# Kernel optimization log

Hardware: AMD Instinct MI355X
Metric: run time of the kernel (lower is better)

The kernel has to match this reference:

```python
"""Hybrid bidirectional encoder trunk: DEPTH layers of parallel head groups.

Each layer: sandwich-normalised token-mixing sub-layer, then a sandwich-normalised
SwiGLU channel mixer. The token mixer runs three head groups side by side on the
same RMS-normalised input through ONE combined input projection:
  A) FNet Fourier mixing: real part of the orthonormal 2-D DFT over
     (positions, group channels) for 4 channel groups of 64
  B) gMLP spatial gating: u * (W_s v + b) with a dense 128x128 position-mixing
     matrix per head (4 heads of 64) applied within 128-position chunks
  C) grouped-query attention (8 q heads, 2 kv heads, head_dim 64) with per-head
     RMS-normalised q/k and 2-D axial rotary positions (row = t // GRID_W,
     col = t % GRID_W), bidirectional, swept in 128-query blocks
Group outputs are RMS-normalised per group, scaled by a learned gain,
concatenated and mapped by ONE output projection.

Inputs: x (BATCH, SEQ, D_MODEL) float32 plus per-layer parameters stacked on a
leading DEPTH axis. Output: (BATCH, SEQ, D_MODEL).
"""
import jax, jax.numpy as jnp
from jax import lax

D_MODEL = 1024
BATCH = 8
SEQ = 4096
DEPTH = 2

GRID_W = 64
HEAD_DIM = 64
FNET_GROUPS = 4
FNET_WIDTH = FNET_GROUPS * HEAD_DIM
SGU_HEADS = 4
SGU_WIDTH = SGU_HEADS * HEAD_DIM
SGU_CHUNK = 128
N_Q_HEADS = 8
N_KV_HEADS = 2
Q_PER_KV = N_Q_HEADS // N_KV_HEADS
Q_WIDTH = N_Q_HEADS * HEAD_DIM
KV_WIDTH = N_KV_HEADS * HEAD_DIM
Q_BLOCK = 128
ROPE_THETA = 10000.0
ROPE_FREQS = HEAD_DIM // 4
D_MIX = FNET_WIDTH + SGU_WIDTH + Q_WIDTH
D_IN = FNET_WIDTH + 2 * SGU_WIDTH + Q_WIDTH + 2 * KV_WIDTH
D_FF = -(-8 * D_MODEL // (3 * 256)) * 256
EPS = 1e-6


def rmsnorm(x, g):
    xf = x.astype(jnp.float32)
    y = xf * lax.rsqrt(jnp.mean(xf * xf, axis=-1, keepdims=True) + EPS)
    return (y * g.astype(jnp.float32)).astype(x.dtype)


def layernorm(x, g):
    xf = x.astype(jnp.float32)
    mu = jnp.mean(xf, axis=-1, keepdims=True)
    var = jnp.mean(jnp.square(xf - mu), axis=-1, keepdims=True)
    y = (xf - mu) * lax.rsqrt(var + EPS)
    return (y * g.astype(jnp.float32)).astype(x.dtype)


def fourier_mix(h):
    b, s, _ = h.shape
    hg = h.reshape(b, s, FNET_GROUPS, HEAD_DIM).astype(jnp.float32)
    y = jnp.fft.fft2(hg, axes=(1, 3), norm="ortho").real
    return y.reshape(b, s, FNET_WIDTH).astype(h.dtype)


def spatial_gating(z, w_s, b_s, g_v):
    b, s, _ = z.shape
    z = jax.nn.gelu(z)
    u, v = z[..., :SGU_WIDTH], z[..., SGU_WIDTH:]
    v = layernorm(v, g_v)
    v = v.reshape(b, s // SGU_CHUNK, SGU_CHUNK, SGU_HEADS, HEAD_DIM)
    sv = jnp.einsum('hpq,bnqhc->bnphc', w_s.astype(v.dtype), v) + b_s.T[:, :, None].astype(v.dtype)
    return u * sv.reshape(b, s, SGU_WIDTH)


def axial_rope_tables(s, dtype):
    rows = s // GRID_W
    row = jnp.repeat(jnp.arange(rows), GRID_W).astype(jnp.float32)
    col = jnp.tile(jnp.arange(GRID_W), rows).astype(jnp.float32)
    freqs = ROPE_THETA ** (-jnp.arange(ROPE_FREQS, dtype=jnp.float32) / ROPE_FREQS)
    ang_r = row[:, None] * freqs
    ang_c = col[:, None] * freqs
    return (jnp.cos(ang_r).astype(dtype), jnp.sin(ang_r).astype(dtype),
            jnp.cos(ang_c).astype(dtype), jnp.sin(ang_c).astype(dtype))


def rope_half(x, cos, sin):
    x1, x2 = x[..., :ROPE_FREQS], x[..., ROPE_FREQS:]
    c, sn = cos[:, None, :], sin[:, None, :]
    return jnp.concatenate([x1 * c - x2 * sn, x2 * c + x1 * sn], axis=-1)


def apply_axial_rope(x, tabs):
    cos_r, sin_r, cos_c, sin_c = tabs
    half = HEAD_DIM // 2
    return jnp.concatenate([rope_half(x[..., :half], cos_r, sin_r),
                            rope_half(x[..., half:], cos_c, sin_c)], axis=-1)


def gqa_attention(q, k, v, g_q, g_k, tabs):
    b, s, _ = q.shape
    q = rmsnorm(q.reshape(b, s, N_Q_HEADS, HEAD_DIM), g_q)
    k = rmsnorm(k.reshape(b, s, N_KV_HEADS, HEAD_DIM), g_k)
    v = v.reshape(b, s, N_KV_HEADS, HEAD_DIM)
    q = apply_axial_rope(q, tabs)
    k = apply_axial_rope(k, tabs)
    qb = q.reshape(b, s // Q_BLOCK, Q_BLOCK, N_KV_HEADS, Q_PER_KV, HEAD_DIM).transpose(1, 0, 2, 3, 4, 5)
    scale = HEAD_DIM ** -0.5

    def block(qblk):
        sc = jnp.einsum('bqkgd,bskd->bkgqs', qblk, k).astype(jnp.float32) * scale
        p = jax.nn.softmax(sc, axis=-1).astype(v.dtype)
        return jnp.einsum('bkgqs,bskd->bqkgd', p, v)

    o = lax.map(block, qb)
    return o.transpose(1, 0, 2, 3, 4, 5).reshape(b, s, Q_WIDTH)


def hybrid_mixer(h, w_in, sgu_w, sgu_b, sgu_g, g_q, g_k, g_mix, w_out, tabs):
    z = h @ w_in
    o0 = FNET_WIDTH
    o1 = o0 + 2 * SGU_WIDTH
    o2 = o1 + Q_WIDTH
    o3 = o2 + KV_WIDTH
    y_f = fourier_mix(z[..., :o0])
    y_s = spatial_gating(z[..., o0:o1], sgu_w, sgu_b, sgu_g)
    y_a = gqa_attention(z[..., o1:o2], z[..., o2:o3], z[..., o3:], g_q, g_k, tabs)
    a0 = FNET_WIDTH
    a1 = a0 + SGU_WIDTH
    y = jnp.concatenate([rmsnorm(y_f, g_mix[:a0]),
                         rmsnorm(y_s, g_mix[a0:a1]),
                         rmsnorm(y_a, g_mix[a1:])], axis=-1)
    return y @ w_out


def swiglu(h, w_gate, w_up, w_down):
    return (jax.nn.silu(h @ w_gate) * (h @ w_up)) @ w_down


def setup_inputs(seed: int = 0) -> dict:
    key = jax.random.key(seed)
    ks = jax.random.split(key, 17)
    f32 = jnp.float32

    def gain(k, shape):
        return (1.0 + 0.02 * jax.random.normal(k, shape, f32)).astype(f32)

    def dense(k, shape, fan_in):
        return (jax.random.normal(k, shape, f32) * fan_in ** -0.5).astype(f32)

    return {
        "x": jax.random.normal(ks[0], (BATCH, SEQ, D_MODEL), f32),
        "g_pre_mix": gain(ks[1], (DEPTH, D_MODEL)),
        "w_in": dense(ks[2], (DEPTH, D_MODEL, D_IN), D_MODEL),
        "sgu_w": dense(ks[3], (DEPTH, SGU_HEADS, SGU_CHUNK, SGU_CHUNK), SGU_CHUNK),
        "sgu_b": gain(ks[4], (DEPTH, SGU_HEADS, SGU_CHUNK)),
        "sgu_g": gain(ks[5], (DEPTH, SGU_WIDTH)),
        "g_q": gain(ks[6], (DEPTH, HEAD_DIM)),
        "g_k": gain(ks[7], (DEPTH, HEAD_DIM)),
        "g_mix": gain(ks[8], (DEPTH, D_MIX)),
        "w_out": dense(ks[9], (DEPTH, D_MIX, D_MODEL), D_MIX),
        "g_post_mix": gain(ks[10], (DEPTH, D_MODEL)),
        "g_pre_ffn": gain(ks[11], (DEPTH, D_MODEL)),
        "w_gate": dense(ks[12], (DEPTH, D_MODEL, D_FF), D_MODEL),
        "w_up": dense(ks[13], (DEPTH, D_MODEL, D_FF), D_MODEL),
        "w_down": dense(ks[14], (DEPTH, D_FF, D_MODEL), D_FF),
        "g_post_ffn": gain(ks[15], (DEPTH, D_MODEL)),
    }


def reference(x, g_pre_mix, w_in, sgu_w, sgu_b, sgu_g, g_q, g_k, g_mix, w_out,
              g_post_mix, g_pre_ffn, w_gate, w_up, w_down, g_post_ffn):
    tabs = axial_rope_tables(x.shape[1], x.dtype)
    for l in range(DEPTH):
        h = rmsnorm(x, g_pre_mix[l])
        m = hybrid_mixer(h, w_in[l], sgu_w[l], sgu_b[l], sgu_g[l], g_q[l], g_k[l],
                         g_mix[l], w_out[l], tabs)
        x = x + rmsnorm(m, g_post_mix[l])
        h = rmsnorm(x, g_pre_ffn[l])
        f = swiglu(h, w_gate[l], w_up[l], w_down[l])
        x = x + rmsnorm(f, g_post_ffn[l])
    return x
```

## Files before the change

### kernel.hip

```cpp
#include <hip/hip_runtime.h>
#include <hip/hip_cooperative_groups.h>
#include <hip/hip_bf16.h>
#include <cstdio>
#include <cstdint>
#include <cmath>
namespace cg = cooperative_groups;

#define LAS __attribute__((address_space(3)))
#define GAS __attribute__((address_space(1)))
typedef unsigned short bf16_t;
typedef short bf16x8 __attribute__((ext_vector_type(8)));
typedef float f32x4 __attribute__((ext_vector_type(4)));
typedef float f32x2 __attribute__((ext_vector_type(2)));
typedef unsigned u32x4 __attribute__((ext_vector_type(4)));
typedef unsigned u32x2 __attribute__((ext_vector_type(2)));

constexpr int NB = 8, SEQ = 4096, DM = 1024, MTOK = NB * SEQ, DIN = 1536, DFF = 2816, DEPTH = 2;
constexpr int ZP = 1280;
constexpr int ZC_U = 0, ZC_V = 256, ZC_Q = 512, ZC_K = 1024, ZC_VA = 1152;
constexpr int OP = 512;
constexpr float EPS = 1e-6f;
constexpr int NWAVES = 8, NTHR = 512;

constexpr size_t MiB = 1u << 20;
// ... 336 lines not shown
  #define PIN(x) asm volatile("" : "+v"(x))
  #define MX3(a, b, c) __builtin_fmaxf(__builtin_fmaxf((a), (b)), (c))
  #define GAPA(MF, A0, A1, A2, A3, W0, W1, PW) do { MF; sacc += A0; sacc += A1; sacc += A2; sacc += A3; PIN(sacc); W0; W1; PIN(PW); SBAR(); } while (0)
  #define EX(v) __builtin_amdgcn_exp2f(v)
  #define GAPB(MF, X, B) do { MF; X[B] = EX(X[B]); X[B + 1] = EX(X[B + 1]); X[B + 2] = EX(X[B + 2]); X[B + 3] = EX(X[B + 3]); PIN(X); SBAR(); } while (0)
  #define VRD(i) do { vlo[i] = vtr(vp_ + (((i) >> 2) * 4096 + ((i) & 3) * 1024)); vhi[i] = vtr(vp_ + (((i) >> 2) * 4096 + ((i) & 3) * 1024 + 512)); } while (0)
  #define KRD(G, j) do { if (G) { kload2(kf, kp0 + sl_next, j); SBAR(); } } while (0)
  #define STEP(C0, C1, P0, P1, t, GK, GV, GL) do { SBAR(); \
    const lds_cptr vp_ = vp0 + sl_prev; \
    VRD(0); SBAR(); float sacc = (P0[0] + P0[1]); \
    GAPA(C0 = __builtin_amdgcn_mfma_f32_32x32x16_bf16(kf[0], qr[0], negm, 0, 0, 0), P0[2], P0[3], P0[4], P0[5],     pw0[0] = PKW(P0, 0), pw0[1] = PKW(P0, 2), pw0); \
    VRD(4); SBAR(); GAPA(C1 = __builtin_amdgcn_mfma_f32_32x32x16_bf16(kf[1], qr[0], negm, 0, 0, 0), P0[6], P0[7], P0[8], P0[9],     pw0[2] = PKW(P0, 4), pw0[3] = PKW(P0, 6), pw0); \
    VRD(1); SBAR(); GAPA(C0 = __builtin_amdgcn_mfma_f32_32x32x16_bf16(kf[2], qr[1], C0, 0, 0, 0),   P0[10], P0[11], P0[12], P0[13], pw1[0] = PKW(P0, 8), pw1[1] = PKW(P0, 10), pw1); \
    VRD(5); SBAR(); GAPA(C1 = __builtin_amdgcn_mfma_f32_32x32x16_bf16(kf[3], qr[1], C1, 0, 0, 0),   P0[14], P0[15], P1[0], P1[1],   pw1[2] = PKW(P0, 12), pw1[3] = PKW(P0, 14), pw1); \
    VRD(2); SBAR(); GAPA(C0 = __builtin_amdgcn_mfma_f32_32x32x16_bf16(kf[4], qr[2], C0, 0, 0, 0),   P1[2], P1[3], P1[4], P1[5],     pw2[0] = PKW(P1, 0), pw2[1] = PKW(P1, 2), pw2); \
    VRD(6); SBAR(); GAPA(C1 = __builtin_amdgcn_mfma_f32_32x32x16_bf16(kf[5], qr[2], C1, 0, 0, 0),   P1[6], P1[7], P1[8], P1[9],     pw2[2] = PKW(P1, 4), pw2[3] = PKW(P1, 6), pw2); \
    VRD(3); SBAR(); GAPA(C0 = __builtin_amdgcn_mfma_f32_32x32x16_bf16(kf[6], qr[3], C0, 0, 0, 0),   P1[10], P1[11], P1[12], P1[13], pw3[0] = PKW(P1, 8), pw3[1] = PKW(P1, 10), pw3); \
    VRD(7); SBAR(); GAPA(C1 = __builtin_amdgcn_mfma_f32_32x32x16_bf16(kf[7], qr[3], C1, 0, 0, 0),   P1[14], P1[15], 0.f, 0.f,       pw3[2] = PKW(P1, 12), pw3[3] = PKW(P1, 14), pw3); \
    l_reg += sacc; \
    if (GK) { DMA_K((t) + 3, sl_cur); } if (GV) { DMA_V((t) + 1, sl_next); } \
    { float a = MX3(C0[0], C0[1], C1[0]), b = MX3(C0[2], C0[3], C1[1]); a = MX3(a, C1[2], C1[3]); \
      _Pragma("unroll") for (int r = 4; r < 16; r += 4) { a = MX3(a, C0[r], C0[r + 1]); b = MX3(b, C0[r + 2], C0[r + 3]); a = MX3(a, C1[r], C1[r + 1]); b = MX3(b, C1[r + 2], C1[r + 3]); } \
      float rm = __builtin_fmaxf(a, b); { auto rr = __builtin_amdgcn_permlane32_swap(__float_as_uint(rm), __float_as_uint(rm), false, false); rm = __builtin_fmaxf(__uint_as_float(rr[0]), __uint_as_float(rr[1])); } \
      resc = false; \
      if (__builtin_expect(__any(rm > (float)THRL), 0)) { const float dl = __builtin_fmaxf(rm, 0.f); mhat += dl; \
        _Pragma("unroll") for (int r = 0; r < 16; ++r) { C0[r] -= dl; C1[r] -= dl; } \
        _Pragma("unroll") for (int r = 0; r < 16; ++r) negm[r] = -mhat; asm volatile("" : "+v"(negm)); \
        const float f = __builtin_amdgcn_exp2f(-dl); l_reg *= f; if (hi == 0) wsf[r32] = f; resc = true; } } \
    SBAR(); \
    GAPB(o[0] = __builtin_amdgcn_mfma_f32_32x32x16_bf16(PAF(0), VFR(0), o[0], 0, 0, 0), C0, 0); \
    GAPB(o[1] = __builtin_amdgcn_mfma_f32_32x32x16_bf16(PAF(0), VFR(4), o[1], 0, 0, 0), C0, 4); \
    KRD(GL, 0); GAPB(o[0] = __builtin_amdgcn_mfma_f32_32x32x16_bf16(PAF(1), VFR(1), o[0], 0, 0, 0), C0, 8); \
    KRD(GL, 1); GAPB(o[1] = __builtin_amdgcn_mfma_f32_32x32x16_bf16(PAF(1), VFR(5), o[1], 0, 0, 0), C0, 12); \
    KRD(GL, 2); GAPB(o[0] = __builtin_amdgcn_mfma_f32_32x32x16_bf16(PAF(2), VFR(2), o[0], 0, 0, 0), C1, 0); \
    KRD(GL, 3); GAPB(o[1] = __builtin_amdgcn_mfma_f32_32x32x16_bf16(PAF(2), VFR(6), o[1], 0, 0, 0), C1, 4); \
    GAPB(o[0] = __builtin_amdgcn_mfma_f32_32x32x16_bf16(PAF(3), VFR(3), o[0], 0, 0, 0), C1, 8); \
    GAPB(o[1] = __builtin_amdgcn_mfma_f32_32x32x16_bf16(PAF(3), VFR(7), o[1], 0, 0, 0), C1, 12); \
    } while (0)
  int t = 1;
  for (; t + 5 < NT; t += 2) {
    STEP(pB0, pB1, pA0, pA1, t, true, true, true);     WAIT_BAR(2); RESC(); ROT();
    STEP(pA0, pA1, pB0, pB1, t + 1, true, true, true); WAIT_BAR(2); RESC(); ROT();
  }
  #define ENDW(tt) do { if ((tt) + 3 < NT) { WAIT_BAR(2); } else if ((tt) + 2 < NT) { WAIT_BAR(1); } else { WAIT_BAR(0); } } while (0)
  for (; t + 1 < NT; t += 2) {
    STEP(pB0, pB1, pA0, pA1, t, (t + 3 < NT), (t + 1 < NT), (t + 1 < NT));         ENDW(t);     RESC(); ROT();
    STEP(pA0, pA1, pB0, pB1, t + 1, (t + 4 < NT), (t + 2 < NT), (t + 2 < NT));     ENDW(t + 1); RESC(); ROT();
  }
  STEP(pB0, pB1, pA0, pA1, NT - 1, false, false, false); RESC();
  { float sacc = pB0[0] + pB0[1]; _Pragma("unroll") for (int r = 2; r < 16; ++r) sacc += pB0[r]; _Pragma("unroll") for (int r = 0; r < 16; ++r) sacc += pB1[r]; l_reg += sacc;
    pw0 = (u32x4){PKW(pB0, 0), PKW(pB0, 2), PKW(pB0, 4), PKW(pB0, 6)}; pw1 = (u32x4){PKW(pB0, 8), PKW(pB0, 10), PKW(pB0, 12), PKW(pB0, 14)}; pw2 = (u32x4){PKW(pB1, 0), PKW(pB1, 2), PKW(pB1, 4), PKW(pB1, 6)}; pw3 = (u32x4){PKW(pB1, 8), PKW(pB1, 10), PKW(pB1, 12), PKW(pB1, 14)};
    SBAR(); pv(o, vb0 + sl_cur, PAF(0), PAF(1), PAF(2), PAF(3)); }
  #undef PKW
  #undef PAF
  #undef VFR
  #undef PIN
  #undef MX3
  #undef GAPA
  #undef GAPB
  #undef EX
  #undef VRD
  #undef KRD
  #undef STEP
  #undef ENDW
  { auto rr = __builtin_amdgcn_permlane32_swap(__float_as_uint(l_reg), __float_as_uint(l_reg), false, false); l_reg = __uint_as_float(rr[0]) + __uint_as_float(rr[1]); }
  if (hi == 0) wsf[32 + r32] = l_reg; asm volatile("s_waitcnt lgkmcnt(0)" ::: "memory");
  float rli[16];
  #pragma unroll
  for (int r = 0; r < 16; ++r) rli[r] = __builtin_amdgcn_rcpf(wsf[32 + crow(r, hi)]);
  bf16* Ow = O + (rowbase + q0 + wid * QBLK) * OP + h * 64;
  { bf16* stg = (bf16*)(shm + LDS_OST) + wid * 2048;
    #pragma unroll
    for (int r = 0; r < 16; ++r) { const int orow = crow(r, hi);
      #pragma unroll
      for (int d0 = 0; d0 < 2; ++d0) stg[orow * 64 + d0 * 32 + r32] = __float2bfloat16(o[d0][r] * rli[r]); }
    asm volatile("s_waitcnt lgkmcnt(0)" ::: "memory");
    #pragma unroll
    for (int i = 0; i < 4; ++i) { const int row = i * 8 + (lane >> 3), ch = lane & 7; const u32x4 v = *(const u32x4*)(stg + row * 64 + ch * 8); *(u32x4*)(Ow + (long)row * OP + ch * 8) = v; } }
  asm volatile("s_waitcnt lgkmcnt(0)\n\ts_barrier" ::: "memory");
  #undef DMA_K
  #undef DMA_V
  #undef START
  #undef RESC
  #undef ROT
}
#undef SBAR
#undef WAIT_BAR
}


#define XB_TMO      128
#define XB_XCNT(j)  (256  + 64 * (j))
#define XB_XSUB(j)  (1280 + 64 * (j))
#define XB_XGEN(j)  (2304 + 64 * (j))
#define XB_TOP      3328
#define XB_TOPGEN   3392
#define XCD_BAR_WORDS 3456
#define XB_SPIN_CAP (1u << 18)
__device__ __forceinline__ unsigned xb_ld(unsigned* p)              { return __hip_atomic_load(p, __ATOMIC_RELAXED, __HIP_MEMORY_SCOPE_AGENT); }
__device__ __forceinline__ unsigned xb_add(unsigned* p, unsigned v) { return __hip_atomic_fetch_add(p, v, __ATOMIC_RELAXED, __HIP_MEMORY_SCOPE_AGENT); }
__device__ __forceinline__ unsigned xb_xcc_id() { return (unsigned)__builtin_amdgcn_s_getreg((3 << 11) | 20) & 0xFu; }
#define XB_SPIN(cond, bar) do { unsigned _sp = 0; while (cond) { __builtin_amdgcn_s_sleep(1); \
    if ((++_sp & 255u) == 0u) { if (xb_ld(&(bar)[XB_TMO])) break; if (_sp > XB_SPIN_CAP) { atomicAdd(&(bar)[XB_TMO], 1u); break; } } } } while (0)
struct XcdBarrier { unsigned* bar; unsigned x; volatile LAS unsigned* st; };
__device__ __forceinline__ XcdBarrier xcd_barrier_post(unsigned* bar, volatile LAS unsigned* st) {
    XcdBarrier b; b.bar = bar; b.x = xb_xcc_id(); b.st = st;
    if (threadIdx.x == 0) (void)xb_add(&bar[XB_XCNT(b.x)], 1u);
    return b;
}
__device__ __forceinline__ void xcd_barrier_complete(unsigned* bar, unsigned x, unsigned& nloc, unsigned& nx) {
    const unsigned G = gridDim.x * gridDim.y * gridDim.z;
    unsigned sum, cnt, mine, sp = 0u;
    for (;;) {
        sum = 0u; cnt = 0u; mine = 0u;
#pragma unroll
        for (unsigned j = 0; j < 16; ++j) { const unsigned c = xb_ld(&bar[XB_XCNT(j)]); sum += c; cnt += (c > 0u) ? 1u : 0u; mine = (j == x) ? c : mine; }
        if (sum == G) break;
        __builtin_amdgcn_s_sleep(1);
        if ((++sp & 255u) == 0u) { if (xb_ld(&bar[XB_TMO])) break; if (sp > XB_SPIN_CAP) { atomicAdd(&bar[XB_TMO], 1u); break; } }
    }
    nloc = mine > 0u ? mine : 1u; nx = cnt > 0u ? cnt : 1u;
}
__device__ __forceinline__ void xcd_barrier(const XcdBarrier& b) {
    asm volatile("s_waitcnt vmcnt(0)" ::: "memory");
    __syncthreads();
    if (threadIdx.x == 0) {
        unsigned* bar = b.bar;
        __builtin_amdgcn_s_waitcnt(0);
        unsigned nloc = b.st[0], nx = b.st[1];
        if (nloc == 0u) { xcd_barrier_complete(bar, b.x, nloc, nx); b.st[0] = nloc; b.st[1] = nx; }
        const unsigned old = xb_add(&bar[XB_XSUB(b.x)], 1u);
        const unsigned gen = old / nloc;
        if (old + 1u == (gen + 1u) * nloc) {
            __builtin_amdgcn_fence(__ATOMIC_RELEASE, "agent");
            asm volatile("s_waitcnt vmcnt(0)" ::: "memory");
            const unsigned og = xb_add(&bar[XB_TOP], 1u);
            const unsigned tg = og / nx;
            if (og + 1u == (tg + 1u) * nx) xb_add(&bar[XB_TOPGEN], 1u);
            else XB_SPIN(xb_ld(&bar[XB_TOPGEN]) == tg, bar);
            __builtin_amdgcn_fence(__ATOMIC_ACQUIRE, "agent");
            xb_add(&bar[XB_XGEN(b.x)], 1u);
            asm volatile("s_waitcnt vmcnt(0)" ::: "memory");
        } else {
            XB_SPIN(xb_ld(&bar[XB_XGEN(b.x)]) == gen, bar);
            __builtin_amdgcn_fence(__ATOMIC_ACQUIRE, "agent");
            asm volatile("s_waitcnt vmcnt(0)" ::: "memory");
        }
    }
    __syncthreads();
}

constexpr int RING_BYTES = 131072, MISC_OFF = RING_BYTES + 320, LDS_BYTES = 147456;
constexpr size_t WS_BAR = 65536;
static_assert(attn_body::LDS_BYTES <= RING_BYTES, "attention scratch");

struct Args { const float* in[16]; float* out; unsigned char* ws; };
enum { I_X = 0, I_GPRE, I_WIN, I_SW, I_SB, I_SG, I_GQ, I_GK, I_GMIX, I_WOUT, I_GPOSTM, I_GPREF, I_WG, I_WU, I_WD, I_GPOSTF };

__device__ __forceinline__ void transpose_item(const float* W, int ldw, int k0, int n0, bf16_t* WT, int ldt, int drow0, LAS float* scr, int lane) {
#pragma unroll 8
    for (int i = 0; i < 32; ++i) { const int kk = 2 * i + (lane >> 5); scr[kk * 33 + (lane & 31)] = W[(size_t)(k0 + kk) * ldw + n0 + (lane & 31)]; }
    asm volatile("s_waitcnt lgkmcnt(0)" ::: "memory");
    const int c = lane & 7;
#pragma unroll
    for (int j = 0; j < 4; ++j) { const int n = (lane >> 3) + 8 * j; const LAS float* s = scr + (8 * c) * 33 + n;
        u32x4 o; o.x = pk2(s[0 * 33], s[1 * 33]); o.y = pk2(s[2 * 33], s[3 * 33]); o.z = pk2(s[4 * 33], s[5 * 33]); o.w = pk2(s[6 * 33], s[7 * 33]);
        *(u32x4*)(WT + (size_t)(drow0 + n) * ldt + k0 + 8 * c) = o; }
    asm volatile("s_waitcnt lgkmcnt(0)" ::: "memory");
}

__device__ __forceinline__ void resnorm_row(const bf16_t* mrow, const float* base, float* out, const float* gpost, const float* gnext, bf16_t* xn, int lane) {
    f32x4 xv[4]; float mv[4][4]; float ss = 0.f;
#pragma unroll
    for (int j = 0; j < 4; ++j) { const u32x2 w = *(const u32x2*)(mrow + 256 * j + 4 * lane); xv[j] = *(const f32x4*)(base + 256 * j + 4 * lane);
        mv[j][0] = bflo(w.x); mv[j][1] = bfhi(w.x); mv[j][2] = bflo(w.y); mv[j][3] = bfhi(w.y);
        ss += (mv[j][0] * mv[j][0] + mv[j][1] * mv[j][1]) + (mv[j][2] * mv[j][2] + mv[j][3] * mv[j][3]); }
    const float r1 = 1.0f / sqrtf(wave_sum(ss) * (1.0f / 1024.0f) + EPS); float s2 = 0.f;
#pragma unroll
    for (int j = 0; j < 4; ++j) { const f32x4 g = *(const f32x4*)(gpost + 256 * j + 4 * lane);
#pragma unroll
        for (int e = 0; e < 4; ++e) { xv[j][e] += mv[j][e] * r1 * g[e]; s2 += xv[j][e] * xv[j][e]; }
        *(f32x4*)(out + 256 * j + 4 * lane) = xv[j]; }
    if (xn) { const float r2 = 1.0f / sqrtf(wave_sum(s2) * (1.0f / 1024.0f) + EPS);
#pragma unroll
        for (int j = 0; j < 4; ++j) { const f32x4 g = *(const f32x4*)(gnext + 256 * j + 4 * lane);
            u32x2 w; w.x = pk2(xv[j][0] * r2 * g[0], xv[j][1] * r2 * g[1]); w.y = pk2(xv[j][2] * r2 * g[2], xv[j][3] * r2 * g[3]);
            *(u32x2*)(xn + 256 * j + 4 * lane) = w; } }
}

__device__ __forceinline__ void sgu_unit(int unit, const bf16_t* Z, const float* Ws, const float* bs, const float* gv, const float* gmix, bf16_t* Y, LAS unsigned char* lds, int tid) {
    const int lane = tid & 63, w = __builtin_amdgcn_readfirstlane(tid >> 6), fr = lane & 15, fq = lane >> 4;
    const int row0 = unit * 128;
    constexpr int VTP = 272;
    LAS unsigned char* VT = lds; LAS float* SS = (LAS float*)(lds + 256 * VTP);
    {
        const int r = tid >> 2, qd = tid & 3;
        const bf16_t* vp = Z + (size_t)(row0 + r) * ZP + ZC_V + 64 * qd;
        u32x4 raw[8]; float s = 0.f;
#pragma unroll
        for (int j = 0; j < 8; ++j) { raw[j] = *(const u32x4*)(vp + 8 * j);
#pragma unroll
            for (int e = 0; e < 4; ++e) s += bflo(raw[j][e]) + bfhi(raw[j][e]); }
        s += __shfl_xor(s, 1); s += __shfl_xor(s, 2);
        const float mu = s * (1.0f / 256.0f); float q = 0.f;
#pragma unroll
        for (int j = 0; j < 8; ++j)
#pragma unroll
            for (int e = 0; e < 4; ++e) { const float a = bflo(raw[j][e]) - mu, b = bfhi(raw[j][e]) - mu; q += a * a + b * b; }
        q += __shfl_xor(q, 1); q += __shfl_xor(q, 2);
        const float rstd = 1.0f / sqrtf(q * (1.0f / 256.0f) + EPS);
#pragma unroll
        for (int j = 0; j < 8; ++j)
#pragma unroll
            for (int e = 0; e < 4; ++e) { const int c = 64 * qd + 8 * j + 2 * e;
                const float a = (bflo(raw[j][e]) - mu) * rstd * gv[c], b = (bfhi(raw[j][e]) - mu) * rstd * gv[c + 1];
                *(LAS bf16_t*)(VT + c * VTP + r * 2) = (bf16_t)f2bf(a); *(LAS bf16_t*)(VT + (c + 1) * VTP + r * 2) = (bf16_t)f2bf(b); }
    }
    __syncthreads();
    const int h = w >> 1, cbase = 64 * h + 32 * (w & 1);
    bf16x8 bfr[2][4];
#pragma unroll
    for (int n = 0; n < 2; ++n)
#pragma unroll
        for (int kk = 0; kk < 4; ++kk) bfr[n][kk] = *(const LAS bf16x8*)(VT + (cbase + 16 * n + fr) * VTP + (32 * kk + 8 * fq) * 2);
    f32x4 acc[8][2];
    const float* Wh = Ws + (size_t)h * 128 * 128;
#pragma unroll
    for (int m = 0; m < 8; ++m) {
        acc[m][0] = (f32x4){0.f, 0.f, 0.f, 0.f}; acc[m][1] = (f32x4){0.f, 0.f, 0.f, 0.f};
#pragma unroll
        for (int kk = 0; kk < 4; ++kk) {
            const float* ap = Wh + (size_t)(16 * m + fr) * 128 + 32 * kk + 8 * fq;
            const f32x4 a0 = *(const f32x4*)ap, a1 = *(const f32x4*)(ap + 4);
            u32x4 aw; aw.x = pk2(a0[0], a0[1]); aw.y = pk2(a0[2], a0[3]); aw.z = pk2(a1[0], a1[1]); aw.w = pk2(a1[2], a1[3]);
            const bf16x8 af = __builtin_bit_cast(bf16x8, aw);
            acc[m][0] = __builtin_amdgcn_mfma_f32_16x16x32_bf16(bfr[0][kk], af, acc[m][0], 0, 0, 0);
            acc[m][1] = __builtin_amdgcn_mfma_f32_16x16x32_bf16(bfr[1][kk], af, acc[m][1], 0, 0, 0);
        }
    }
#pragma unroll
    for (int m = 0; m < 8; ++m) { const int p = 16 * m + fr; const float bias = bs[h * 128 + p]; float ss = 0.f;
#pragma unroll
        for (int n = 0; n < 2; ++n) { const int c = cbase + 16 * n + 4 * fq; const u32x2 uw = *(const u32x2*)(Z + (size_t)(row0 + p) * ZP + ZC_U + c);
            f32x4 v = acc[m][n]; v[0] = (v[0] + bias) * bflo(uw.x); v[1] = (v[1] + bias) * bfhi(uw.x); v[2] = (v[2] + bias) * bflo(uw.y); v[3] = (v[3] + bias) * bfhi(uw.y);
            acc[m][n] = v; ss += (v[0] * v[0] + v[1] * v[1]) + (v[2] * v[2] + v[3] * v[3]); }
        ss += __shfl_xor(ss, 16); ss += __shfl_xor(ss, 32);
        if (fq == 0) SS[w * 128 + p] = ss; }
    __syncthreads();
#pragma unroll
    for (int m = 0; m < 8; ++m) { const int p = 16 * m + fr; float tot = 0.f;
#pragma unroll
        for (int ww = 0; ww < 8; ++ww) tot += SS[ww * 128 + p];
        const float rr = 1.0f / sqrtf(tot * (1.0f / 256.0f) + EPS);
#pragma unroll
        for (int n = 0; n < 2; ++n) { const int c = cbase + 16 * n + 4 * fq; const f32x4 g = *(const f32x4*)(gmix + 256 + c); const f32x4 v = acc[m][n];
            u32x2 ow; ow.x = pk2(v[0] * rr * g[0], v[1] * rr * g[1]); ow.y = pk2(v[2] * rr * g[2], v[3] * rr * g[3]);
            *(u32x2*)(Y + (size_t)(row0 + p) * DM + 256 + c) = ow; } }
    __syncthreads();
}

__global__ void __launch_bounds__(NTHR, 2) hybrid_fwd(Args args) {
    extern __shared__ __attribute__((aligned(16))) unsigned char lds_raw[];
    cg::grid_group grid = cg::this_grid();
    LAS unsigned char* lds = (LAS unsigned char*)lds_raw;
    const int tid = threadIdx.x, lane = tid & 63, wave = __builtin_amdgcn_readfirstlane(tid >> 6);
    const int G = gridDim.x; const int bx = blockIdx.x; const int vcu = (G % 8 == 0) ? (bx % 8) * (G / 8) + bx / 8 : bx;
    const int gw = vcu * NWAVES + wave, NGW = G * NWAVES;
    unsigned char* ws = args.ws;
    float* ropec = (float*)(ws + WS_CTL); float* ropes = ropec + 1024;
    bf16_t* XN = (bf16_t*)(ws + WS_XN); bf16_t* MB = (bf16_t*)(ws + WS_MB); float* PP = (float*)(ws + WS_MB);
    bf16_t* HB = (bf16_t*)(ws + WS_H); bf16_t* Zm = (bf16_t*)(ws + WS_Z); bf16_t* ZFt = (bf16_t*)(ws + WS_ZF); bf16_t* OB = (bf16_t*)(ws + WS_O); bf16_t* Y = (bf16_t*)(ws + WS_Y);
    bf16_t* DFTM = (bf16_t*)(ws + WS_DFT);
    const float* x_in = args.in[I_X]; float* out = args.out;

    unsigned* barw = (unsigned*)(ws + WS_BAR);
    volatile LAS unsigned* MISC = (volatile LAS unsigned*)(lds + MISC_OFF);
    if (bx == 0) for (int i = tid; i < XCD_BAR_WORDS; i += NTHR) __hip_atomic_store(barw + i, 0u, __ATOMIC_RELAXED, __HIP_MEMORY_SCOPE_AGENT);
    if (tid < 2) MISC[tid] = 0u;
    {
        LAS float* scr = (LAS float*)(lds + wave * 16384);
        constexpr int IT_IN = 16 * 40, IT_OUT = 16 * 32, IT_G = 16 * 88, IT_D = 44 * 32, IT_L = IT_IN + IT_OUT + 2 * IT_G + IT_D;
        for (int it = gw; it < DEPTH * IT_L; it += NGW) {
            const int l = it / IT_L; int r = it % IT_L; unsigned char* wl = ws + WS_W + (size_t)l * WL_SIZE;
            if (r < IT_IN) { const int kb = r / 40, nb = r % 40; transpose_item(args.in[I_WIN] + (size_t)l * DM * DIN, DIN, 64 * kb, 256 + 32 * nb, (bf16_t*)(wl + WL_IN), DM, 32 * nb, scr, lane); continue; } r -= IT_IN;
            if (r < IT_OUT) { const int kb = r / 32, nb = r % 32; transpose_item(args.in[I_WOUT] + (size_t)l * DM * DM, DM, 64 * kb, 32 * nb, (bf16_t*)(wl + WL_OUT), DM, 32 * nb, scr, lane); continue; } r -= IT_OUT;
            if (r < 2 * IT_G) { const int up = r >= IT_G; if (up) r -= IT_G; const int kb = r / 88, nb = r % 88; const int n0 = 32 * nb;
                transpose_item(args.in[up ? I_WU : I_WG] + (size_t)l * DM * DFF, DFF, 64 * kb, n0, (bf16_t*)(wl + WL_GU), DM, 256 * (n0 >> 7) + (n0 & 127) + (up ? 128 : 0), scr, lane); continue; } r -= 2 * IT_G;
            { const int kb = r / 32, nb = r % 32; transpose_item(args.in[I_WD] + (size_t)l * DFF * DM, DM, 64 * kb, 32 * nb, (bf16_t*)(wl + WL_DN), DFF, 32 * nb, scr, lane); }
        }
        {
            float sn64, cs64; sincospif((float)lane * (1.0f / 32.0f), &sn64, &cs64);
            for (int it = gw; it < DEPTH * 4096; it += NGW) {
                const int l = it >> 12, k = (it & 4095) >> 2, g = it & 3;
                const float wv = args.in[I_WIN][(size_t)l * DM * DIN + (size_t)k * DIN + 64 * g + lane];
                float ac = 0.f, as = 0.f;
#pragma unroll 8
                for (int c = 0; c < 64; ++c) { const float wc = __shfl(wv, c); const int idx = (c * lane) & 63; ac += wc * __shfl(cs64, idx); as += wc * __shfl(sn64, idx); }
                bf16_t* wf = (bf16_t*)(ws + WS_W + (size_t)l * WL_SIZE + WL_F);
                wf[(size_t)(64 * g + lane) * DM + k] = (bf16_t)f2bf(ac); wf[(size_t)(256 + 64 * g + lane) * DM + k] = (bf16_t)f2bf(as);
            }
        }
        if (bx == 0) { for (int i = tid; i < 1024; i += NTHR) { const int p = i >> 4, j = i & 15; const float fr_ = powf(10000.0f, -(float)j / 16.0f); const float ang = (float)p * fr_; ropec[i] = cosf(ang); ropes[i] = sinf(ang); } }
        { int lane_ = lane; asm volatile("" : "+v"(lane_)); const int lane = lane_;
        for (int m = gw; m < MTOK; m += NGW) {
            const float* xr = x_in + (size_t)m * DM; f32x4 v[4]; float ss = 0.f;
#pragma unroll
            for (int j = 0; j < 4; ++j) { v[j] = *(const f32x4*)(xr + 256 * j + 4 * lane); ss += (v[j][0] * v[j][0] + v[j][1] * v[j][1]) + (v[j][2] * v[j][2] + v[j][3] * v[j][3]); }
            const float r = 1.0f / sqrtf(wave_sum(ss) * (1.0f / 1024.0f) + EPS);
#pragma unroll
            for (int j = 0; j < 4; ++j) { const f32x4 g = *(const f32x4*)(args.in[I_GPRE] + 256 * j + 4 * lane);
                u32x2 w; w.x = pk2(v[j][0] * r * g[0], v[j][1] * r * g[1]); w.y = pk2(v[j][2] * r * g[2], v[j][3] * r * g[3]);
                *(u32x2*)(XN + (size_t)m * DM + 256 * j + 4 * lane) = w; }
        } }
        __syncthreads();
        {
            LAS unsigned* tab = (LAS unsigned*)lds;
            for (int j = tid; j < 4096; j += NTHR) { float s, c; sincospif((float)j * (1.0f / 2048.0f), &s, &c); tab[j] = f2bf(c) | (f2bf(-s) << 16); }
            __syncthreads();
            for (int it = vcu * NTHR + tid; it < 4096 * 512; it += G * NTHR) { const int k = it >> 9, n0 = (it & 511) * 8;
                unsigned t[8];
#pragma unroll
                for (int e = 0; e < 8; ++e) t[e] = tab[(k * (n0 + e)) & 4095];
                u32x4 cw, sw;
                cw.x = (t[0] & 0xffffu) | (t[1] << 16); cw.y = (t[2] & 0xffffu) | (t[3] << 16); cw.z = (t[4] & 0xffffu) | (t[5] << 16); cw.w = (t[6] & 0xffffu) | (t[7] << 16);
                sw.x = (t[0] >> 16) | (t[1] & 0xffff0000u); sw.y = (t[2] >> 16) | (t[3] & 0xffff0000u); sw.z = (t[4] >> 16) | (t[5] & 0xffff0000u); sw.w = (t[6] >> 16) | (t[7] & 0xffff0000u);
                *(u32x4*)(DFTM + (size_t)k * 4096 + n0) = cw; *(u32x4*)(DFTM + (size_t)4096 * 4096 + (size_t)k * 4096 + n0) = sw; }
            __syncthreads();
        }
    }
    grid.sync();
    const XcdBarrier xbar = xcd_barrier_post(barw, MISC);
#define GSYNC() xcd_barrier(xbar)

#pragma unroll 1
    for (int l = 0; l < DEPTH; ++l) {
        unsigned char* wl = ws + WS_W + (size_t)l * WL_SIZE;
        const float* gmix = args.in[I_GMIX] + l * 1024;
        {
            pg8::Gemm g{XN, (const bf16_t*)(wl + WL_IN), DM, DM, DM}; pg8::StaticOrder S; S.init(MTOK, 1280, G, bx);
            pg8::EpiBf16<1> E{Zm, ZP};
            pg8::gemm_phase<pg8::EpiBf16<1>, pg8::StaticOrder, true>(lds, g, S, E);
        }
        {
            pg8::Gemm g{(const bf16_t*)(wl + WL_F), XN, DM, DM, DM}; pg8::StaticOrder S; S.init(512, MTOK, G, G - 1 - bx);
            pg8::EpiBf16<0> E{ZFt, MTOK};
            pg8::gemm_phase<pg8::EpiBf16<0>, pg8::StaticOrder, true>(lds, g, S, E);
        }
        GSYNC();
        {
            const float* gk = args.in[I_GK] + l * 64;
            { int lane_ = lane; asm volatile("" : "+v"(lane_)); const int lane = lane_;
            for (int m = gw; m < MTOK; m += NGW) {
                const int hh = lane >> 5, j = lane & 31, t = j >> 4, i = j & 15;
                bf16_t* kp = Zm + (size_t)m * ZP + ZC_K + hh * 64 + 32 * t + i;
                const float a = bflo((unsigned)kp[0]), b = bflo((unsigned)kp[16]);
                float ss = a * a + b * b;
#pragma unroll
                for (int o = 1; o < 32; o <<= 1) ss += __shfl_xor(ss, o);
                const float r = 1.0f / sqrtf(ss * (1.0f / 64.0f) + EPS);
                const int pos = m & (SEQ - 1), pp = t ? (pos & 63) : (pos >> 6);
                const float cs = ropec[pp * 16 + i], sn = ropes[pp * 16 + i];
                const float x1 = a * r * gk[32 * t + i], x2 = b * r * gk[32 * t + 16 + i];
                kp[0] = (bf16_t)f2bf(x1 * cs - x2 * sn); kp[16] = (bf16_t)f2bf(x2 * cs + x1 * sn);
            } }
            int tid_ = tid; asm volatile("" : "+v"(tid_));
            for (int u = vcu; u < MTOK / 128; u += G)
                sgu_unit(u, Zm, args.in[I_SW] + (size_t)l * 4 * 128 * 128, args.in[I_SB] + l * 512, args.in[I_SG] + l * 256, gmix, Y, lds, tid_);
            for (int u = vcu; u < 256; u += G) {
                const int part = u >> 7, b = (u >> 4) & 7, mt = u & 15;
                pg8::Gemm g{DFTM + (size_t)part * 4096 * 4096, ZFt + (size_t)part * 256 * MTOK + (size_t)b * SEQ, 4096, MTOK, 4096};
                pg8::OneUnit S{mt, 0, 1};
                pg8::EpiF32 E{PP + (size_t)part * MTOK * 256 + (size_t)b * SEQ * 256, 256, 1.0f / 512.0f};
                pg8::gemm_phase<pg8::EpiF32, pg8::OneUnit, false>(lds, g, S, E);
            }
        }
        GSYNC();
        {
            const float* gq = args.in[I_GQ] + l * 64;
            for (int idx = vcu; idx < 1024; idx += G) {
                const int x = (idx & 255) >> 5, j = idx & 31, i = idx >> 8, lu = i * 32 + j, pair = 2 * x + (lu >> 6), wi = lu & 63;
                const int b = pair >> 1, kvh = pair & 1, h = kvh * 4 + (wi >> 4), qb = wi & 15;
                attn_body::attn_unit<8>(b, h, qb, (const attn_body::bf16*)Zm, (attn_body::bf16*)OB, gq, ropec, ropes, (char*)lds_raw);
            }
        }
        GSYNC();
        { int lane_ = lane; asm volatile("" : "+v"(lane_)); const int lane = lane_;
        for (int m = gw; m < MTOK; m += NGW) {
            { const f32x4 p0 = *(const f32x4*)(PP + (size_t)m * 256 + 4 * lane), p1 = *(const f32x4*)(PP + (size_t)MTOK * 256 + (size_t)m * 256 + 4 * lane);
              const f32x4 y = p0 + p1; const float ss = wave_sum((y[0] * y[0] + y[1] * y[1]) + (y[2] * y[2] + y[3] * y[3]));
              const float r = 1.0f / sqrtf(ss * (1.0f / 256.0f) + EPS); const f32x4 g = *(const f32x4*)(gmix + 4 * lane);
              u32x2 w; w.x = pk2(y[0] * r * g[0], y[1] * r * g[1]); w.y = pk2(y[2] * r * g[2], y[3] * r * g[3]);
              *(u32x2*)(Y + (size_t)m * DM + 4 * lane) = w; }
            { const u32x4 ow = *(const u32x4*)(OB + (size_t)m * OP + 8 * lane); float v[8];
#pragma unroll
              for (int e = 0; e < 4; ++e) { v[2 * e] = bflo(ow[e]); v[2 * e + 1] = bfhi(ow[e]); }
              float ss = 0.f;
#pragma unroll
              for (int e = 0; e < 8; ++e) ss += v[e] * v[e];
              const float r = 1.0f / sqrtf(wave_sum(ss) * (1.0f / 512.0f) + EPS);
              const f32x4 g0 = *(const f32x4*)(gmix + 512 + 8 * lane), g1 = *(const f32x4*)(gmix + 512 + 8 * lane + 4);
              u32x4 w; w.x = pk2(v[0] * r * g0[0], v[1] * r * g0[1]); w.y = pk2(v[2] * r * g0[2], v[3] * r * g0[3]); w.z = pk2(v[4] * r * g1[0], v[5] * r * g1[1]); w.w = pk2(v[6] * r * g1[2], v[7] * r * g1[3]);
              *(u32x4*)(Y + (size_t)m * DM + 512 + 8 * lane) = w; }
        } }
        GSYNC();
        {
            pg8::Gemm g{Y, (const bf16_t*)(wl + WL_OUT), DM, DM, DM}; pg8::StaticOrder S; S.init(MTOK, DM, G, bx);
            pg8::EpiBf16<0> E{MB, DM};
            pg8::gemm_phase<pg8::EpiBf16<0>, pg8::StaticOrder, true>(lds, g, S, E);
        }
        GSYNC();
        { int lane_ = lane; asm volatile("" : "+v"(lane_));
        for (int m = gw; m < MTOK; m += NGW)
            resnorm_row(MB + (size_t)m * DM, (l == 0 ? x_in : out) + (size_t)m * DM, out + (size_t)m * DM, args.in[I_GPOSTM] + l * DM, args.in[I_GPREF] + l * DM, XN + (size_t)m * DM, lane_); }
        GSYNC();
        {
            pg8::Gemm g{XN, (const bf16_t*)(wl + WL_GU), DM, DM, DM}; pg8::StaticOrder S; S.init(MTOK, 2 * DFF, G, bx);
            pg8::EpiSwiglu E{HB, DFF};
            pg8::gemm_phase<pg8::EpiSwiglu, pg8::StaticOrder, true>(lds, g, S, E);
        }
        GSYNC();
        {
            pg8::Gemm g{HB, (const bf16_t*)(wl + WL_DN), DFF, DFF, DFF}; pg8::StaticOrder S; S.init(MTOK, DM, G, bx);
            pg8::EpiBf16<0> E{MB, DM};
            pg8::gemm_phase<pg8::EpiBf16<0>, pg8::StaticOrder, true>(lds, g, S, E);
        }
        GSYNC();
        {
            const bool more = (l + 1 < DEPTH);
            int lane_ = lane; asm volatile("" : "+v"(lane_));
            for (int m = gw; m < MTOK; m += NGW)
                resnorm_row(MB + (size_t)m * DM, out + (size_t)m * DM, out + (size_t)m * DM, args.in[I_GPOSTF] + l * DM, more ? args.in[I_GPRE] + (l + 1) * DM : nullptr, more ? XN + (size_t)m * DM : nullptr, lane_);
            if (more) GSYNC();
        }
    }
}

extern "C" void kernel_launch(void* const* d_in, const int* in_sizes, int n_in, void* d_out, int out_size, void* d_ws, size_t ws_size, hipStream_t stream) {
    static int grid = 0;
    if (grid == 0) {
        if (n_in != 16 || in_sizes[0] != MTOK * DM || out_size != MTOK * DM || ws_size < WS_END) { fprintf(stderr, "kernel_launch: unexpected shapes (n_in %d, in0 %d, out %d, ws %zu)\n", n_in, n_in > 0 ? in_sizes[0] : -1, out_size, ws_size); grid = -1; return; }
        int dev = 0, cus = 0, per_cu = 0;
        hipGetDevice(&dev); hipDeviceGetAttribute(&cus, hipDeviceAttributeMultiprocessorCount, dev);
        hipFuncSetAttribute((const void*)hybrid_fwd, hipFuncAttributeMaxDynamicSharedMemorySize, LDS_BYTES);
        hipOccupancyMaxActiveBlocksPerMultiprocessor(&per_cu, (const void*)hybrid_fwd, NTHR, LDS_BYTES);
        if (per_cu < 1) { fprintf(stderr, "kernel_launch: occupancy query reports %d blocks per CU\n", per_cu); per_cu = 1; }
        (void)hipGetLastError();
        grid = cus * (per_cu > 1 ? 1 : per_cu);
    }
    if (grid < 0) return;
    Args a{};
    for (int i = 0; i < 16; ++i) a.in[i] = (const float*)d_in[i];
    a.out = (float*)d_out; a.ws = (unsigned char*)d_ws;
    void* kargs[] = {&a};
    hipError_t e = hipLaunchCooperativeKernel((const void*)hybrid_fwd, dim3(grid), dim3(NTHR), kargs, LDS_BYTES, stream);
    if (e != hipSuccess) fprintf(stderr, "cooperative launch failed: %s (grid %d)\n", hipGetErrorString(e), grid);
}
```

Before: 2.788 ms.

## Replace dense 4096-point DFT GEMM with 64x64 Cooley-Tukey FFT via MFMA

Replaces the dense 4096x4096 DFT-matrix GEMM over sequence positions with a two-stage 64x64 factorised DFT. Each wave handles one column, does both stages with bf16 MFMAs against small cos/sin fragments, and applies twiddles in between. This removes the large DFT matrix build and its quadratic-cost GEMM, and stores a real bf16 result instead of two fp32 partials. The FNet normalisation pass now transposes through LDS per 128-token tile, and the extra bf16 rounding of the intermediate stage may change accuracy.

Result: faster. 2.563 ms (-8.1%).

```diff
diff --git a/kernel.hip b/kernel.hip
--- a/kernel.hip
+++ b/kernel.hip
@@ -512,6 +512,8 @@
 
 constexpr int RING_BYTES = 131072, MISC_OFF = RING_BYTES + 320, LDS_BYTES = 147456;
 constexpr size_t WS_BAR = 65536;
+constexpr size_t WS_TW = 131072;
+constexpr size_t WS_FC = 196608, WS_FS = 196608 + 8192;
 static_assert(attn_body::LDS_BYTES <= RING_BYTES, "attention scratch");
 
 struct Args { const float* in[16]; float* out; unsigned char* ws; };
@@ -619,6 +621,65 @@
     __syncthreads();
 }
 
+__device__ __forceinline__ void fft_col(int col, const bf16_t* ZFt, bf16_t* YFt, const f32x2* TW, const u32x4* FCI, const u32x4* FSI, LAS unsigned char* wl, int lane) {
+    { int l_ = lane; asm volatile("" : "+v"(l_)); lane = l_; }
+    const int b = col >> 8, c = col & 255, fr = lane & 15, fq = lane >> 4;
+    const bf16_t* a1 = ZFt + (size_t)c * MTOK + (size_t)b * SEQ; const bf16_t* b1 = ZFt + (size_t)(256 + c) * MTOK + (size_t)b * SEQ;
+#pragma unroll
+    for (int j = 0; j < 8; ++j) { const int q = 64 * j + lane, n1 = q >> 3, n20 = (q & 7) * 8;
+        const u32x4 va = *(const u32x4*)(a1 + 64 * n1 + n20), vb = *(const u32x4*)(b1 + 64 * n1 + n20);
+#pragma unroll
+        for (int e = 0; e < 8; ++e) { const unsigned xa = (e & 1) ? (va[e >> 1] >> 16) : (va[e >> 1] & 0xffffu), xb = ((e & 1) ? (vb[e >> 1] >> 16) : (vb[e >> 1] & 0xffffu)) ^ 0x8000u;
+            const int off = (n20 + e) * 128 + (((n1 >> 3) ^ e) * 16) + (n1 & 7) * 2;
+            *(LAS bf16_t*)(wl + off) = (bf16_t)xa; *(LAS bf16_t*)(wl + 8192 + off) = (bf16_t)xb; } }
+    bf16x8 Cf[8], Sf[8];
+#pragma unroll
+    for (int f = 0; f < 8; ++f) { Cf[f] = __builtin_bit_cast(bf16x8, FCI[f * 64 + lane]); Sf[f] = __builtin_bit_cast(bf16x8, FSI[f * 64 + lane]); }
+    f32x4 Tre[4][4], Tim[4][4];
+#pragma unroll
+    for (int m = 0; m < 4; ++m)
+#pragma unroll
+        for (int nb = 0; nb < 4; ++nb) { Tre[m][nb] = (f32x4){0.f, 0.f, 0.f, 0.f}; Tim[m][nb] = (f32x4){0.f, 0.f, 0.f, 0.f}; }
+#pragma unroll
+    for (int nb = 0; nb < 4; ++nb)
+#pragma unroll
+        for (int kk = 0; kk < 2; ++kk) { const int roff = (16 * nb + fr) * 128 + (((4 * kk + fq) ^ (fr & 7)) * 16);
+            const u32x4 zr = *(const LAS u32x4*)(wl + roff), zi = *(const LAS u32x4*)(wl + 8192 + roff); const u32x4 nz = zr ^ 0x80008000u;
+            const bf16x8 zre = __builtin_bit_cast(bf16x8, zr), zim = __builtin_bit_cast(bf16x8, zi), nzre = __builtin_bit_cast(bf16x8, nz);
+#pragma unroll
+            for (int m = 0; m < 4; ++m) {
+                Tre[m][nb] = __builtin_amdgcn_mfma_f32_16x16x32_bf16(zre, Cf[2 * m + kk], Tre[m][nb], 0, 0, 0); Tre[m][nb] = __builtin_amdgcn_mfma_f32_16x16x32_bf16(zim, Sf[2 * m + kk], Tre[m][nb], 0, 0, 0);
+                Tim[m][nb] = __builtin_amdgcn_mfma_f32_16x16x32_bf16(zim, Cf[2 * m + kk], Tim[m][nb], 0, 0, 0); Tim[m][nb] = __builtin_amdgcn_mfma_f32_16x16x32_bf16(nzre, Sf[2 * m + kk], Tim[m][nb], 0, 0, 0); } }
+#pragma unroll
+    for (int m = 0; m < 4; ++m)
+#pragma unroll
+        for (int nb = 0; nb < 4; ++nb) { const int k1 = 16 * m + fr, n2 = 16 * nb + 4 * fq; float r2[4], i2[4];
+#pragma unroll
+            for (int e = 0; e < 4; ++e) { const f32x2 tw = TW[k1 * (n2 + e)]; const float re = Tre[m][nb][e], im = Tim[m][nb][e]; r2[e] = re * tw.x - im * tw.y; i2[e] = re * tw.y + im * tw.x; }
+            u32x2 wr, wi; wr.x = pk2(r2[0], r2[1]); wr.y = pk2(r2[2], r2[3]); wi.x = pk2(i2[0], i2[1]); wi.y = pk2(i2[2], i2[3]);
+            const int off = k1 * 128 + (((2 * nb + (fq >> 1)) ^ (fr & 7)) * 16) + (fq & 1) * 8;
+            *(LAS u32x2*)(wl + off) = wr; *(LAS u32x2*)(wl + 8192 + off) = wi; }
+    f32x4 R[4][4];
+#pragma unroll
+    for (int m = 0; m < 4; ++m)
+#pragma unroll
+        for (int nb = 0; nb < 4; ++nb) R[m][nb] = (f32x4){0.f, 0.f, 0.f, 0.f};
+#pragma unroll
+    for (int nb = 0; nb < 4; ++nb)
+#pragma unroll
+        for (int kk = 0; kk < 2; ++kk) { const int roff = (16 * nb + fr) * 128 + (((4 * kk + fq) ^ (fr & 7)) * 16);
+            const bf16x8 tre = *(const LAS bf16x8*)(wl + roff), tim = *(const LAS bf16x8*)(wl + 8192 + roff);
+#pragma unroll
+            for (int m = 0; m < 4; ++m) { R[m][nb] = __builtin_amdgcn_mfma_f32_16x16x32_bf16(tre, Cf[2 * m + kk], R[m][nb], 0, 0, 0); R[m][nb] = __builtin_amdgcn_mfma_f32_16x16x32_bf16(tim, Sf[2 * m + kk], R[m][nb], 0, 0, 0); } }
+    bf16_t* yo = YFt + (size_t)c * MTOK + (size_t)b * SEQ;
+#pragma unroll
+    for (int m = 0; m < 4; ++m)
+#pragma unroll
+        for (int nb = 0; nb < 4; ++nb) { const f32x4 v = R[m][nb] * (1.0f / 512.0f); u32x2 w; w.x = pk2(v[0], v[1]); w.y = pk2(v[2], v[3]);
+            *(u32x2*)(yo + 64 * (16 * m + fr) + 16 * nb + 4 * fq) = w; }
+    asm volatile("s_waitcnt lgkmcnt(0)" ::: "memory");
+}
+
 __global__ void __launch_bounds__(NTHR, 2) hybrid_fwd(Args args) {
     extern __shared__ __attribute__((aligned(16))) unsigned char lds_raw[];
     cg::grid_group grid = cg::this_grid();
@@ -628,9 +689,10 @@
     const int gw = vcu * NWAVES + wave, NGW = G * NWAVES;
     unsigned char* ws = args.ws;
     float* ropec = (float*)(ws + WS_CTL); float* ropes = ropec + 1024;
-    bf16_t* XN = (bf16_t*)(ws + WS_XN); bf16_t* MB = (bf16_t*)(ws + WS_MB); float* PP = (float*)(ws + WS_MB);
+    bf16_t* XN = (bf16_t*)(ws + WS_XN); bf16_t* MB = (bf16_t*)(ws + WS_MB);
     bf16_t* HB = (bf16_t*)(ws + WS_H); bf16_t* Zm = (bf16_t*)(ws + WS_Z); bf16_t* ZFt = (bf16_t*)(ws + WS_ZF); bf16_t* OB = (bf16_t*)(ws + WS_O); bf16_t* Y = (bf16_t*)(ws + WS_Y);
-    bf16_t* DFTM = (bf16_t*)(ws + WS_DFT);
+    bf16_t* YFt = (bf16_t*)(ws + WS_MB);
+    f32x2* TW = (f32x2*)(ws + WS_TW); u32x4* FCI = (u32x4*)(ws + WS_FC); u32x4* FSI = (u32x4*)(ws + WS_FS);
     const float* x_in = args.in[I_X]; float* out = args.out;
 
     unsigned* barw = (unsigned*)(ws + WS_BAR);
@@ -672,21 +734,10 @@
                 u32x2 w; w.x = pk2(v[j][0] * r * g[0], v[j][1] * r * g[1]); w.y = pk2(v[j][2] * r * g[2], v[j][3] * r * g[3]);
                 *(u32x2*)(XN + (size_t)m * DM + 256 * j + 4 * lane) = w; }
         } }
-        __syncthreads();
-        {
-            LAS unsigned* tab = (LAS unsigned*)lds;
-            for (int j = tid; j < 4096; j += NTHR) { float s, c; sincospif((float)j * (1.0f / 2048.0f), &s, &c); tab[j] = f2bf(c) | (f2bf(-s) << 16); }
-            __syncthreads();
-            for (int it = vcu * NTHR + tid; it < 4096 * 512; it += G * NTHR) { const int k = it >> 9, n0 = (it & 511) * 8;
-                unsigned t[8];
-#pragma unroll
-                for (int e = 0; e < 8; ++e) t[e] = tab[(k * (n0 + e)) & 4095];
-                u32x4 cw, sw;
-                cw.x = (t[0] & 0xffffu) | (t[1] << 16); cw.y = (t[2] & 0xffffu) | (t[3] << 16); cw.z = (t[4] & 0xffffu) | (t[5] << 16); cw.w = (t[6] & 0xffffu) | (t[7] << 16);
-                sw.x = (t[0] >> 16) | (t[1] & 0xffff0000u); sw.y = (t[2] >> 16) | (t[3] & 0xffff0000u); sw.z = (t[4] >> 16) | (t[5] & 0xffff0000u); sw.w = (t[6] >> 16) | (t[7] & 0xffff0000u);
-                *(u32x4*)(DFTM + (size_t)k * 4096 + n0) = cw; *(u32x4*)(DFTM + (size_t)4096 * 4096 + (size_t)k * 4096 + n0) = sw; }
-            __syncthreads();
-        }
+        if (bx == 0) for (int j = tid; j < 4096; j += NTHR) { float sn, cs; sincospif((float)j * (1.0f / 2048.0f), &sn, &cs); TW[j] = (f32x2){cs, -sn}; }
+        if (bx == (G > 1 ? 1 : 0)) for (int i = tid; i < 4096; i += NTHR) { const int f = i >> 9, ln = (i >> 3) & 63, e = i & 7, row = 16 * (f >> 1) + (ln & 15), k = 32 * (f & 1) + 8 * (ln >> 4) + e;
+            float sn, cs; sincospif((float)((row * k) & 63) * (1.0f / 32.0f), &sn, &cs);
+            ((bf16_t*)FCI)[(f * 64 + ln) * 8 + e] = (bf16_t)f2bf(cs); ((bf16_t*)FSI)[(f * 64 + ln) * 8 + e] = (bf16_t)f2bf(sn); }
     }
     grid.sync();
     const XcdBarrier xbar = xcd_barrier_post(barw, MISC);
@@ -726,13 +777,8 @@
             int tid_ = tid; asm volatile("" : "+v"(tid_));
             for (int u = vcu; u < MTOK / 128; u += G)
                 sgu_unit(u, Zm, args.in[I_SW] + (size_t)l * 4 * 128 * 128, args.in[I_SB] + l * 512, args.in[I_SG] + l * 256, gmix, Y, lds, tid_);
-            for (int u = vcu; u < 256; u += G) {
-                const int part = u >> 7, b = (u >> 4) & 7, mt = u & 15;
-                pg8::Gemm g{DFTM + (size_t)part * 4096 * 4096, ZFt + (size_t)part * 256 * MTOK + (size_t)b * SEQ, 4096, MTOK, 4096};
-                pg8::OneUnit S{mt, 0, 1};
-                pg8::EpiF32 E{PP + (size_t)part * MTOK * 256 + (size_t)b * SEQ * 256, 256, 1.0f / 512.0f};
-                pg8::gemm_phase<pg8::EpiF32, pg8::OneUnit, false>(lds, g, S, E);
-            }
+            { int lane_ = lane; asm volatile("" : "+v"(lane_));
+              for (int col = gw; col < NB * 256; col += NGW) fft_col(col, ZFt, YFt, TW, FCI, FSI, lds + wave * 16384, lane_); }
         }
         GSYNC();
         {
@@ -744,24 +790,35 @@
             }
         }
         GSYNC();
-        { int lane_ = lane; asm volatile("" : "+v"(lane_)); const int lane = lane_;
-        for (int m = gw; m < MTOK; m += NGW) {
-            { const f32x4 p0 = *(const f32x4*)(PP + (size_t)m * 256 + 4 * lane), p1 = *(const f32x4*)(PP + (size_t)MTOK * 256 + (size_t)m * 256 + 4 * lane);
-              const f32x4 y = p0 + p1; const float ss = wave_sum((y[0] * y[0] + y[1] * y[1]) + (y[2] * y[2] + y[3] * y[3]));
-              const float r = 1.0f / sqrtf(ss * (1.0f / 256.0f) + EPS); const f32x4 g = *(const f32x4*)(gmix + 4 * lane);
-              u32x2 w; w.x = pk2(y[0] * r * g[0], y[1] * r * g[1]); w.y = pk2(y[2] * r * g[2], y[3] * r * g[3]);
-              *(u32x2*)(Y + (size_t)m * DM + 4 * lane) = w; }
-            { const u32x4 ow = *(const u32x4*)(OB + (size_t)m * OP + 8 * lane); float v[8];
-#pragma unroll
-              for (int e = 0; e < 4; ++e) { v[2 * e] = bflo(ow[e]); v[2 * e + 1] = bfhi(ow[e]); }
-              float ss = 0.f;
-#pragma unroll
-              for (int e = 0; e < 8; ++e) ss += v[e] * v[e];
-              const float r = 1.0f / sqrtf(wave_sum(ss) * (1.0f / 512.0f) + EPS);
-              const f32x4 g0 = *(const f32x4*)(gmix + 512 + 8 * lane), g1 = *(const f32x4*)(gmix + 512 + 8 * lane + 4);
-              u32x4 w; w.x = pk2(v[0] * r * g0[0], v[1] * r * g0[1]); w.y = pk2(v[2] * r * g0[2], v[3] * r * g0[3]); w.z = pk2(v[4] * r * g1[0], v[5] * r * g1[1]); w.w = pk2(v[6] * r * g1[2], v[7] * r * g1[3]);
-              *(u32x4*)(Y + (size_t)m * DM + 512 + 8 * lane) = w; }
-        } }
+        { int tid_ = tid; asm volatile("" : "+v"(tid_)); const int lane = tid_ & 63;
+          constexpr int TP = 516;
+          for (int tile = vcu; tile < MTOK / 128; tile += G) { const int t0 = tile * 128;
+#pragma unroll
+            for (int j = 0; j < 8; ++j) { const int idx = j * NTHR + tid_, c = idx >> 4, tk8 = idx & 15;
+                const u32x4 v = *(const u32x4*)(YFt + (size_t)c * MTOK + t0 + 8 * tk8);
+#pragma unroll
+                for (int e = 0; e < 8; ++e) *(LAS bf16_t*)(lds + (8 * tk8 + e) * TP + 2 * c) = (bf16_t)((e & 1) ? (v[e >> 1] >> 16) : (v[e >> 1] & 0xffffu)); }
+            __syncthreads();
+            const f32x2 g0 = *(const f32x2*)(gmix + 2 * lane), g1 = *(const f32x2*)(gmix + 128 + 2 * lane);
+#pragma unroll 4
+            for (int i = 0; i < 16; ++i) { const int tk = 16 * wave + i; const unsigned w0 = *(const LAS unsigned*)(lds + tk * TP + 4 * lane), w1 = *(const LAS unsigned*)(lds + tk * TP + 256 + 4 * lane);
+                const float a = bflo(w0), b = bfhi(w0), c = bflo(w1), d = bfhi(w1);
+                const float r = 1.0f / sqrtf(wave_sum((a * a + b * b) + (c * c + d * d)) * (1.0f / 256.0f) + EPS);
+                bf16_t* yr = Y + (size_t)(t0 + tk) * DM;
+                *(unsigned*)(yr + 2 * lane) = pk2(a * r * g0.x, b * r * g0.y); *(unsigned*)(yr + 128 + 2 * lane) = pk2(c * r * g1.x, d * r * g1.y); }
+            __syncthreads(); }
+          for (int m = gw; m < MTOK; m += NGW) {
+            const u32x4 ow = *(const u32x4*)(OB + (size_t)m * OP + 8 * lane); float v[8];
+#pragma unroll
+            for (int e = 0; e < 4; ++e) { v[2 * e] = bflo(ow[e]); v[2 * e + 1] = bfhi(ow[e]); }
+            float ss = 0.f;
+#pragma unroll
+            for (int e = 0; e < 8; ++e) ss += v[e] * v[e];
+            const float r = 1.0f / sqrtf(wave_sum(ss) * (1.0f / 512.0f) + EPS);
+            const f32x4 g0 = *(const f32x4*)(gmix + 512 + 8 * lane), g1 = *(const f32x4*)(gmix + 512 + 8 * lane + 4);
+            u32x4 w; w.x = pk2(v[0] * r * g0[0], v[1] * r * g0[1]); w.y = pk2(v[2] * r * g0[2], v[3] * r * g0[3]); w.z = pk2(v[4] * r * g1[0], v[5] * r * g1[1]); w.w = pk2(v[6] * r * g1[2], v[7] * r * g1[3]);
+            *(u32x4*)(Y + (size_t)m * DM + 512 + 8 * lane) = w; }
+        }
         GSYNC();
         {
             pg8::Gemm g{Y, (const bf16_t*)(wl + WL_OUT), DM, DM, DM}; pg8::StaticOrder S; S.init(MTOK, DM, G, bx);
```
